# Optimization experiments

Hardware: AMD Instinct MI355X
Metric: run time of the kernel (lower is better)

## Reference

```python
"""Bidirectional hybrid encoder trunk: DEPTH parallel-branch residual layers plus a final RMSNorm.

Each layer: h = RMSNorm(x); ONE combined input projection of h whose columns are split among
  branch A: HGRN2 gated linear recurrence with state expansion (8 heads, 128x128 state per head),
            one forward and one backward chunkwise scan with separate forget gates and lower bounds,
            summed, per-head RMSNorm, times a SiLU gate path;
  branch B: chunked spatial gating unit (gMLP), u * (W_s v + b) with a full (bidirectional) 128x128
            position-mixing matrix per channel group over chunks of 128 positions, times a SiLU gate path;
  two per-channel sigmoid merge gates computed from h.
Branches are projected to D_MODEL, merged as sigmoid(g_A)*P_A(y_A) + sigmoid(g_B)*P_B(y_B), passed
through ONE output projection and added to the residual stream.

Input  x: (BATCH, SEQ, D_MODEL) float32.  Output: (BATCH, SEQ, D_MODEL).
"""
import jax, jax.numpy as jnp
from jax import lax

D_MODEL = 1024
BATCH = 8
SEQ = 4096
DEPTH = 4

HGRN_KDIM = 128
HGRN_VDIM = 128
HGRN_HEADS = D_MODEL // HGRN_KDIM
HGRN_WIDTH = HGRN_HEADS * HGRN_KDIM
GLA_CHUNK = 64
SG_CHUNK = 128
SG_GROUP_CH = 128
SG_GROUPS = D_MODEL // SG_GROUP_CH
SG_WIDTH = SG_GROUPS * SG_GROUP_CH
IN_SPLITS = (HGRN_WIDTH, HGRN_WIDTH, HGRN_WIDTH, HGRN_WIDTH, HGRN_WIDTH,
             SG_WIDTH, SG_WIDTH, SG_WIDTH, D_MODEL, D_MODEL)
IN_WIDTH = 5 * HGRN_WIDTH + 3 * SG_WIDTH + 2 * D_MODEL
RMS_EPS = 1e-6
LN_EPS = 1e-5
LB_FLOOR = 1e-20


def _rmsnorm(x, w, eps=RMS_EPS):
    xf = x.astype(jnp.float32)
    y = xf * lax.rsqrt(jnp.mean(xf * xf, axis=-1, keepdims=True) + eps)
    return (y * w.astype(jnp.float32)).astype(x.dtype)


def _layernorm(x, w, b, eps=LN_EPS):
    xf = x.astype(jnp.float32)
    mu = jnp.mean(xf, axis=-1, keepdims=True)
    var = jnp.mean(jnp.square(xf - mu), axis=-1, keepdims=True)
    y = (xf - mu) * lax.rsqrt(var + eps)
    return (y * w.astype(jnp.float32) + b.astype(jnp.float32)).astype(x.dtype)


def _gla_chunked(q, k, v, log_f):
    """S_t = diag(f_t) S_{t-1} + k_t v_t^T ; o_t = S_t^T q_t, chunkwise.
    q, k, log_f: (B, H, S, dk); v: (B, H, S, dv); returns (B, H, S, dv)."""
    b, h, s, dk = q.shape
    dv = v.shape[-1]
    n = s // GLA_CHUNK

    def to_chunks(t):
        return jnp.moveaxis(t.reshape(b, h, n, GLA_CHUNK, t.shape[-1]), 2, 0)

    qc, kc, vc = to_chunks(q), to_chunks(k), to_chunks(v)
    gc = jnp.cumsum(to_chunks(log_f), axis=-2)
    mask = jnp.tril(jnp.ones((GLA_CHUNK, GLA_CHUNK), dtype=bool))[:, :, None]

    def step(state, xs):
        qb, kb, vb, gb = xs
        diff = gb[..., :, None, :] - gb[..., None, :, :]
        decay = jnp.where(mask, jnp.exp(jnp.where(mask, diff, 0.0)), 0.0)
        attn = jnp.einsum('bhtd,bhsd,bhtsd->bhts', qb, kb, decay)
        o = jnp.einsum('bhts,bhsv->bhtv', attn, vb)
        o = o + jnp.einsum('bhtd,bhdv->bhtv', qb * jnp.exp(gb), state)
        g_last = gb[..., -1:, :]
        k_dec = kb * jnp.exp(g_last - gb)
        state = state * jnp.exp(g_last[..., 0, :])[..., None] + jnp.einsum('bhsd,bhsv->bhdv', k_dec, vb)
        return state, o

    state0 = jnp.zeros((b, h, dk, dv), jnp.float32)
    _, outs = lax.scan(step, state0, (qc, kc, vc, gc))
    return jnp.moveaxis(outs, 0, 2).reshape(b, h, s, dv)


def _hgrn2_forget(f_raw, lb):
    """f = lb + (1 - lb) * sigmoid(z); returns (k = 1 - f, log f) in float32."""
    z = f_raw.astype(jnp.float32)
    k = (1.0 - lb) * jax.nn.sigmoid(-z)
    log_f = jnp.logaddexp(jnp.log(jnp.maximum(lb, LB_FLOOR)),
                          jnp.log1p(-lb) + jax.nn.log_sigmoid(z))
    return k, log_f


def _hgrn2_branch(q_raw, ffwd_raw, fbwd_raw, i_raw, g_raw, lb_fwd, lb_bwd, gnorm_w):
    """Bidirectional HGRN2 with output group norm and SiLU gate. Inputs (B,S,HGRN_WIDTH)."""
    b, s, _ = q_raw.shape

    def heads(t):
        return t.reshape(b, s, HGRN_HEADS, -1).transpose(0, 2, 1, 3).astype(jnp.float32)

    def flip(t):
        return jnp.flip(t, axis=2)

    q = heads(jax.nn.silu(q_raw)) * (HGRN_KDIM ** -0.5)
    v = heads(i_raw)
    k_f, g_f = _hgrn2_forget(ffwd_raw, lb_fwd)
    k_b, g_b = _hgrn2_forget(fbwd_raw, lb_bwd)
    o_fwd = _gla_chunked(q, heads(k_f), v, heads(g_f))
    o_bwd = flip(_gla_chunked(flip(q), flip(heads(k_b)), flip(v), flip(heads(g_b))))
    o = (o_fwd + o_bwd).transpose(0, 2, 1, 3)
    o = _rmsnorm(o, gnorm_w).reshape(b, s, HGRN_HEADS * HGRN_VDIM)
    return (o * jax.nn.silu(g_raw.astype(jnp.float32))).astype(q_raw.dtype)


def _spatial_gating_branch(u_raw, v_raw, g_raw, ln_w, ln_b, w_s, b_s):
    """gMLP spatial gating over chunks of SG_CHUNK positions, per channel group, with SiLU gate."""
    b, s, _ = u_raw.shape
    u = jax.nn.gelu(u_raw)
    v = _layernorm(jax.nn.gelu(v_raw), ln_w, ln_b)
    vc = v.reshape(b, s // SG_CHUNK, SG_CHUNK, SG_GROUPS, SG_GROUP_CH)
    mixed = jnp.einsum('gts,bnsgc->bntgc', w_s, vc) + b_s.T[None, None, :, :, None]
    return u * mixed.reshape(b, s, SG_WIDTH) * jax.nn.silu(g_raw)


def setup_inputs(seed: int = 0) -> dict:
    key = jax.random.key(seed)
    ks = jax.random.split(key, 16)
    f32 = jnp.float32
    x = jax.random.normal(ks[0], (BATCH, SEQ, D_MODEL), f32)
    norm_w = 1.0 + 0.05 * jax.random.normal(ks[1], (DEPTH, D_MODEL), f32)
    w_in = jax.random.normal(ks[2], (DEPTH, D_MODEL, IN_WIDTH), f32) * D_MODEL ** -0.5
    lower_bounds = 0.1 * jax.random.normal(ks[3], (DEPTH, 2, HGRN_WIDTH), f32)
    gnorm_w = 1.0 + 0.05 * jax.random.normal(ks[4], (DEPTH, HGRN_VDIM), f32)
    ln_w = 1.0 + 0.05 * jax.random.normal(ks[5], (DEPTH, SG_WIDTH), f32)
    ln_b = 0.02 * jax.random.normal(ks[6], (DEPTH, SG_WIDTH), f32)
    w_s = jax.random.normal(ks[7], (DEPTH, SG_GROUPS, SG_CHUNK, SG_CHUNK), f32) * SG_CHUNK ** -0.5
    b_s = 1.0 + 0.1 * jax.random.normal(ks[8], (DEPTH, SG_GROUPS, SG_CHUNK), f32)
    w_proj_a = jax.random.normal(ks[9], (DEPTH, HGRN_WIDTH, D_MODEL), f32) * HGRN_WIDTH ** -0.5
    w_proj_b = jax.random.normal(ks[10], (DEPTH, SG_WIDTH, D_MODEL), f32) * SG_WIDTH ** -0.5
    w_out = jax.random.normal(ks[11], (DEPTH, D_MODEL, D_MODEL), f32) * D_MODEL ** -0.5
    final_norm_w = 1.0 + 0.05 * jax.random.normal(ks[12], (D_MODEL,), f32)
    return {"x": x, "norm_w": norm_w, "w_in": w_in, "lower_bounds": lower_bounds,
            "gnorm_w": gnorm_w, "ln_w": ln_w, "ln_b": ln_b, "w_s": w_s, "b_s": b_s,
            "w_proj_a": w_proj_a, "w_proj_b": w_proj_b, "w_out": w_out,
            "final_norm_w": final_norm_w}


def reference(x, norm_w, w_in, lower_bounds, gnorm_w, ln_w, ln_b, w_s, b_s,
              w_proj_a, w_proj_b, w_out, final_norm_w):
    lb = jax.nn.softmax(lower_bounds.astype(jnp.float32), axis=0)
    lb = jnp.cumsum(lb, axis=0) - lb[0]
    split_points = []
    acc = 0
    for size in IN_SPLITS[:-1]:
        acc += size
        split_points.append(acc)
    for layer in range(DEPTH):
        h = _rmsnorm(x, norm_w[layer])
        proj = jnp.einsum('bsd,de->bse', h, w_in[layer])
        (q_raw, ffwd_raw, fbwd_raw, i_raw, ga_raw,
         u_raw, v_raw, gb_raw, ma_raw, mb_raw) = jnp.split(proj, split_points, axis=-1)
        y_a = _hgrn2_branch(q_raw, ffwd_raw, fbwd_raw, i_raw, ga_raw,
                            lb[layer, 0], lb[layer, 1], gnorm_w[layer])
        y_b = _spatial_gating_branch(u_raw, v_raw, gb_raw, ln_w[layer], ln_b[layer],
                                     w_s[layer], b_s[layer])
        merged = (jax.nn.sigmoid(ma_raw) * jnp.einsum('bsw,wd->bsd', y_a, w_proj_a[layer])
                  + jax.nn.sigmoid(mb_raw) * jnp.einsum('bsw,wd->bsd', y_b, w_proj_b[layer]))
        x = x + jnp.einsum('bsd,de->bse', merged, w_out[layer])
    return _rmsnorm(x, final_norm_w)
```

## Files before the change

### kernel.hip

```cpp
#include <hip/hip_runtime.h>
#include <hip/hip_cooperative_groups.h>
#include <cstdio>
namespace cg = cooperative_groups;

#define LAS __attribute__((address_space(3)))
#define DI __device__ __forceinline__
typedef unsigned short bf16_t;
typedef short bf16x8 __attribute__((ext_vector_type(8)));
typedef float f32x4 __attribute__((ext_vector_type(4)));
typedef float f32x2 __attribute__((ext_vector_type(2)));
typedef float f32x16 __attribute__((ext_vector_type(16)));
typedef unsigned u32x4 __attribute__((ext_vector_type(4)));
typedef unsigned u32x2 __attribute__((ext_vector_type(2)));
typedef __bf16 bf16v2 __attribute__((ext_vector_type(2)));

constexpr int D = 1024, SEQ = 4096, MH = 16384, M_ALL = 32768, DEPTH = 4, NIN = 10240;
constexpr int LDS_BYTES = 163840;
constexpr float LOG2E = 1.4426950408889634f;
constexpr size_t ARR = (size_t)MH * D;

constexpr size_t WS_WIN = 1ull << 20;
constexpr size_t WS_WA = WS_WIN + (size_t)NIN * D * 2;
constexpr size_t WS_WB = WS_WA + (size_t)D * D * 2;
constexpr size_t WS_WO = WS_WB + (size_t)D * D * 2;
constexpr size_t WS_H = WS_WO + (size_t)D * D * 2;
constexpr size_t WS_OUT9 = WS_H + (size_t)M_ALL * D * 2;
constexpr size_t WS_OF = WS_OUT9 + 9 * ARR * 2;
constexpr size_t WS_X = WS_OF + 2 * ARR * 2;
constexpr size_t WS_AC = WS_X + (size_t)64 * 32 * 16384 * 2;
constexpr size_t WS_ST = WS_AC + (size_t)64 * 32 * 128 * 4;
constexpr size_t WS_LBT = WS_ST + (size_t)MH * 8;
constexpr size_t WS_END = WS_LBT + 4096 * 4;

DI unsigned pk2(float lo, float hi) { f32x2 v = {lo, hi}; bf16v2 r = __builtin_convertvector(v, bf16v2); return __builtin_bit_cast(unsigned, r); }
DI float bflo(unsigned w) { return __uint_as_float(w << 16); }
DI float bfhi(unsigned w) { return __uint_as_float(w & 0xffff0000u); }
DI float fexp2(float x) { return __builtin_amdgcn_exp2f(x); }
DI float frcp(float x) { return __builtin_amdgcn_rcpf(x); }
DI float sigmoidf_(float x) { return frcp(1.0f + fexp2(-x * LOG2E)); }
DI float siluf_(float x) { return x * sigmoidf_(x); }
DI float geluf_(float x) { const float t = x + 0.044715f * x * x * x; return x * frcp(1.0f + fexp2(-2.3022082f * t)); }
DI float wave_sum(float v) {
#pragma unroll
    for (int o = 1; o < 64; o <<= 1) v += __shfl_xor(v, o);
    return v;
}
#define LDS_WAIT() asm volatile("s_waitcnt lgkmcnt(0)" ::: "memory")
template <int CTRL, int ROWMASK, bool BC> DI float dpp_f(float x) { return __int_as_float(__builtin_amdgcn_update_dpp(0, __float_as_int(x), CTRL, ROWMASK, 0xf, BC)); }
DI int opaque_tid() { int t = threadIdx.x; asm volatile("" : "+v"(t)); return t; }


#define XB_TMO      128
#define XB_XCNT(j)  (256  + 64 * (j))
#define XB_XSUB(j)  (1280 + 64 * (j))
#define XB_XGEN(j)  (2304 + 64 * (j))
#define XB_TOP      3328
#define XB_TOPGEN   3392
#define XCD_BAR_WORDS 3456
#define XB_SPIN_CAP (1u << 18)
DI unsigned xb_ld(unsigned* p)              { return __hip_atomic_load(p, __ATOMIC_RELAXED, __HIP_MEMORY_SCOPE_AGENT); }
DI unsigned xb_add(unsigned* p, unsigned v) { return __hip_atomic_fetch_add(p, v, __ATOMIC_RELAXED, __HIP_MEMORY_SCOPE_AGENT); }
DI unsigned xb_xcc_id() { return (unsigned)__builtin_amdgcn_s_getreg((3 << 11) | 20) & 0xFu; }
#define XB_SPIN(cond, bar) do { unsigned _sp = 0; while (cond) { __builtin_amdgcn_s_sleep(1); \
    if ((++_sp & 255u) == 0u) { if (xb_ld(&(bar)[XB_TMO])) break; if (_sp > XB_SPIN_CAP) { atomicAdd(&(bar)[XB_TMO], 1u); break; } } } } while (0)
struct XcdBarrier { unsigned* bar; unsigned x; volatile LAS unsigned* st; };
DI XcdBarrier xcd_barrier_post(unsigned* bar, volatile LAS unsigned* st) {
    XcdBarrier b; b.bar = bar; b.x = xb_xcc_id(); b.st = st;
    if (threadIdx.x == 0) (void)xb_add(&bar[XB_XCNT(b.x)], 1u);
    return b;
}
DI void xcd_barrier_complete(unsigned* bar, unsigned x, unsigned& nloc, unsigned& nx) {
    const unsigned G = gridDim.x * gridDim.y * gridDim.z;
    unsigned sum, cnt, mine, sp = 0u;
    for (;;) {
        sum = 0u; cnt = 0u; mine = 0u;
#pragma unroll
        for (unsigned j = 0; j < 16; ++j) { const unsigned c = xb_ld(&bar[XB_XCNT(j)]); sum += c; cnt += (c > 0u) ? 1u : 0u; mine = (j == x) ? c : mine; }
        if (sum == G) break;
        __builtin_amdgcn_s_sleep(1);
        if ((++sp & 255u) == 0u) { if (xb_ld(&bar[XB_TMO])) break; if (sp > XB_SPIN_CAP) { atomicAdd(&bar[XB_TMO], 1u); break; } }
    }
    nloc = mine > 0u ? mine : 1u; nx = cnt > 0u ? cnt : 1u;
}
DI void xcd_barrier(const XcdBarrier& b) {
    asm volatile("s_waitcnt vmcnt(0)" ::: "memory");
    __syncthreads();
    if (threadIdx.x == 0) {
        unsigned* bar = b.bar;
        __builtin_amdgcn_s_waitcnt(0);
        unsigned nloc = b.st[0], nx = b.st[1];
        if (nloc == 0u) { xcd_barrier_complete(bar, b.x, nloc, nx); b.st[0] = nloc; b.st[1] = nx; }
        const unsigned old = xb_add(&bar[XB_XSUB(b.x)], 1u);
        const unsigned gen = old / nloc;
        if (old + 1u == (gen + 1u) * nloc) {
            __builtin_amdgcn_fence(__ATOMIC_RELEASE, "agent");
            asm volatile("s_waitcnt vmcnt(0)" ::: "memory");
            const unsigned og = xb_add(&bar[XB_TOP], 1u);
            const unsigned tg = og / nx;
            if (og + 1u == (tg + 1u) * nx) xb_add(&bar[XB_TOPGEN], 1u);
            else XB_SPIN(xb_ld(&bar[XB_TOPGEN]) == tg, bar);
            __builtin_amdgcn_fence(__ATOMIC_ACQUIRE, "agent");
            xb_add(&bar[XB_XGEN(b.x)], 1u);
            asm volatile("s_waitcnt vmcnt(0)" ::: "memory");
        } else {
            XB_SPIN(xb_ld(&bar[XB_XGEN(b.x)]) == gen, bar);
            __builtin_amdgcn_fence(__ATOMIC_ACQUIRE, "agent");
            asm volatile("s_waitcnt vmcnt(0)" ::: "memory");
        }
    }
    __syncthreads();
}

namespace pg8 {
constexpr int BM = 256, BK = 64, HALF = 128, HTB = HALF * BK * 2, STAGE_BYTES = 8 * HTB, NXCD = 8, WGM = 8;
DI int lds_byte(int r, int c) { const int st = (r >> 4) * 2 + (c >> 5), rr = r & 15, cc = c & 31, ob = rr * 64 + cc * 2; return st * 1024 + (ob ^ (((ob >> 9) & 1) << 5)); }
DI void stage_rc(int b, int& R, int& C) { const int st = b / 1024, sb = b % 1024, swz = sb ^ (((sb >> 9) & 1) << 5); R = (st >> 1) * 16 + swz / 64; C = (st & 1) * 32 + (swz % 64) / 2; }
DI int perm32(int rho) { const int n = rho >> 4, i = rho & 15; return 8 * (i >> 2) + 4 * n + (i & 3); }

struct Unit { int pm, pn, sel; };
struct Gemm { const bf16_t* A0; const bf16_t* A1; const bf16_t* B0; const bf16_t* B1; int K; };
struct Order {
    int nM, nN, nwg, G, c, dual;
    DI void init(int M, int N, int G_, int c_, int dual_) { nM = M / BM; nN = N / BM; nwg = nM * nN; G = G_; c = c_; dual = dual_; }
    DI bool next(int i, Unit& u) const {
        const int ti = dual ? (i >> 1) : i; u.sel = dual ? (i & 1) : 0;
        const long L = (long)ti * G + c; if (L >= nwg) return false;
        int wgid = (int)L; { const int q = nwg / NXCD, r = nwg % NXCD, xcd = wgid % NXCD, off = wgid / NXCD; wgid = (xcd < r ? xcd * (q + 1) : r * (q + 1) + (xcd - r) * q) + off; }
        const int nig = WGM * nN, gid = wgid / nig, fm = gid * WGM, gsz = (nM - fm) < WGM ? (nM - fm) : WGM;
        u.pm = fm + ((wgid % nig) % gsz); u.pn = (wgid % nig) / gsz; return true;
    }
};

template <class Epi>
DI void gemm_phase(LAS unsigned char* lds, const Gemm g, const Order& S, const Epi& E) {
    const int tid = opaque_tid(), wid = __builtin_amdgcn_readfirstlane(tid >> 6), lane = tid & 63, wr = wid >> 2, wc = wid & 3, fr = lane & 15, fq = lane >> 4;
    const int K = g.K, nt = K / BK;
    unsigned voffA[2], voffB[2];
#pragma unroll
    for (int i = 0; i < 2; ++i) { int R, C; stage_rc(tid * 16 + i * 8192, R, C); const int Rb = Epi::PERM ? ((R & ~31) + perm32(R & 31)) : R;
        voffA[i] = (unsigned)(R * K + C) * 2u; voffB[i] = (unsigned)(Rb * K + C) * 2u; }
    const size_t kstep = (size_t)(BK * 2);
    const size_t hstep = (size_t)HALF * K * 2;
    const size_t tstep = 2 * hstep;
    const unsigned ldsw = (unsigned)wid * 1024u;
    const int aoff = lds_byte(wr * 64 + fr, fq * 8), boff = lds_byte(wc * 32 + fr, fq * 8);
#define PG8_SA(b, h) (((b) * 2 + (h)) * HTB)
#define PG8_SB(b, h) ((4 + (b) * 2 + (h)) * HTB)
#define PG8_STAGE(bufoff, gbase, voff) do { _Pragma("unroll") for (int _i = 0; _i < 2; ++_i) \
        __builtin_amdgcn_global_load_lds((const unsigned*)((const char*)(gbase) + (voff)[_i]), (LAS unsigned*)(lds + (bufoff) + ldsw + _i * 8192), 16, 0, 0); } while (0)
#define PG8_LDA(dst, b, h) do { _Pragma("unroll") for (int m = 0; m < 4; ++m) _Pragma("unroll") for (int k = 0; k < 2; ++k) dst[m][k] = *(const LAS bf16x8*)(lds + PG8_SA(b, h) + aoff + m * 2048 + k * 1024); } while (0)
#define PG8_LDB(dst, b, h) do { _Pragma("unroll") for (int n = 0; n < 2; ++n) _Pragma("unroll") for (int k = 0; k < 2; ++k) dst[n][k] = *(const LAS bf16x8*)(lds + PG8_SB(b, h) + boff + n * 2048 + k * 1024); } while (0)
#define PG8_MMA(ai, bj, At, Bt) do { __builtin_amdgcn_s_setprio(1); _Pragma("unroll") for (int m = 0; m < 4; ++m) _Pragma("unroll") for (int n = 0; n < 2; ++n) _Pragma("unroll") for (int k = 0; k < 2; ++k) \
        acc[ai][bj][m][n] = __builtin_amdgcn_mfma_f32_16x16x32_bf16(Bt[n][k], At[m][k], acc[ai][bj][m][n], 0, 0, 0); __builtin_amdgcn_s_setprio(0); } while (0)
#define PG8_WAIT_V(n) asm volatile("s_waitcnt vmcnt(" #n ")" ::: "memory")
#define PG8_WAIT_L(n) asm volatile("s_waitcnt lgkmcnt(" #n ")" ::: "memory")
#define PG8_BAR __builtin_amdgcn_s_barrier()
#define PG8_SCHED __builtin_amdgcn_sched_barrier(0)
    Unit cur, nxt; int ui = 0;
    if (!S.next(0, cur)) return;
    f32x4 acc[2][2][4][2];
#pragma unroll
    for (int a = 0; a < 2; ++a)
#pragma unroll
        for (int b = 0; b < 2; ++b)
#pragma unroll
            for (int m = 0; m < 4; ++m)
#pragma unroll
                for (int n = 0; n < 2; ++n) acc[a][b][m][n] = (f32x4){0.f, 0.f, 0.f, 0.f};
    bf16x8 At[4][2], B0[2][2], B1[2][2];
    const char* cA = (const char*)(cur.sel ? g.A1 : g.A0) + (size_t)cur.pm * tstep; const char* cB = (const char*)(cur.sel ? g.B1 : g.B0) + (size_t)cur.pn * tstep;
    PG8_STAGE(PG8_SB(0, 0), cB, voffB); PG8_STAGE(PG8_SB(0, 1), cB + hstep, voffB); PG8_STAGE(PG8_SA(0, 0), cA, voffA); PG8_STAGE(PG8_SA(0, 1), cA + hstep, voffA);
    if (wr == 1) PG8_BAR;
    PG8_WAIT_V(2); PG8_BAR;
    PG8_STAGE(PG8_SB(1, 0), cB + kstep, voffB); PG8_STAGE(PG8_SA(1, 0), cA + kstep, voffA); PG8_STAGE(PG8_SB(1, 1), cB + hstep + kstep, voffB);
    PG8_WAIT_V(6); PG8_BAR;
    for (;;) {
        const bool has_next = S.next(ui + 1, nxt);
        const char* nA = has_next ? (const char*)(nxt.sel ? g.A1 : g.A0) + (size_t)nxt.pm * tstep : cA; const char* nB = has_next ? (const char*)(nxt.sel ? g.B1 : g.B0) + (size_t)nxt.pn * tstep : cB;
        for (int t = 0; t < nt; t += 2) {
            const bool last = (t == nt - 2);
            const char* a1 = cA + (size_t)(t + 1) * kstep;
            const char* a2 = last ? nA : cA + (size_t)(t + 2) * kstep; const char* b2 = last ? nB : cB + (size_t)(t + 2) * kstep;
            const char* a3 = a2 + kstep; const char* b3 = b2 + kstep;
            PG8_LDB(B0, 0, 0); PG8_LDB(B1, 0, 1); PG8_SCHED; PG8_LDA(At, 0, 0); PG8_STAGE(PG8_SA(1, 1), a1 + hstep, voffA);
            PG8_WAIT_V(8); PG8_WAIT_L(0); PG8_BAR; PG8_MMA(0, 0, At, B0); PG8_MMA(0, 1, At, B1); PG8_BAR; PG8_SCHED;
            PG8_LDA(At, 0, 1); PG8_STAGE(PG8_SB(0, 0), b2, voffB); PG8_STAGE(PG8_SB(0, 1), b2 + hstep, voffB); PG8_STAGE(PG8_SA(0, 0), a2, voffA);
            PG8_WAIT_V(8); PG8_WAIT_L(0); PG8_BAR; PG8_MMA(1, 0, At, B0); PG8_MMA(1, 1, At, B1); PG8_BAR; PG8_SCHED;
            PG8_LDB(B0, 1, 0); PG8_LDB(B1, 1, 1); PG8_SCHED; PG8_LDA(At, 1, 0); PG8_STAGE(PG8_SA(0, 1), a2 + hstep, voffA);
            PG8_WAIT_V(8); PG8_WAIT_L(0); PG8_BAR; PG8_MMA(0, 0, At, B0); PG8_MMA(0, 1, At, B1); PG8_BAR; PG8_SCHED;
            PG8_LDA(At, 1, 1); PG8_STAGE(PG8_SB(1, 0), b3, voffB); PG8_STAGE(PG8_SB(1, 1), b3 + hstep, voffB); PG8_STAGE(PG8_SA(1, 0), a3, voffA);
            PG8_WAIT_V(8); PG8_WAIT_L(0); PG8_BAR; PG8_MMA(1, 0, At, B0); PG8_MMA(1, 1, At, B1); PG8_BAR; PG8_SCHED;
        }
        if (wr == 0) PG8_BAR;
        E(acc, cur, wr, wc, fr, fq);
        if (!has_next) break;
#pragma unroll
        for (int a = 0; a < 2; ++a)
#pragma unroll
            for (int b = 0; b < 2; ++b)
#pragma unroll
                for (int m = 0; m < 4; ++m)
#pragma unroll
                    for (int n = 0; n < 2; ++n) acc[a][b][m][n] = (f32x4){0.f, 0.f, 0.f, 0.f};
        cur = nxt; cA = nA; cB = nB; ++ui;
        if (wr == 1) PG8_BAR;
    }
    PG8_WAIT_V(0);
    PG8_BAR;
#undef PG8_SA
#undef PG8_SB
#undef PG8_STAGE
#undef PG8_LDA
#undef PG8_LDB
#undef PG8_MMA
#undef PG8_WAIT_V
#undef PG8_WAIT_L
#undef PG8_BAR
#undef PG8_SCHED
}
}

template <int ACT> DI float act_fn(float x) {
    if (ACT == 0) return x;
    if (ACT == 1) return siluf_(x) * 0.08838834764831845f;
    if (ACT == 2) return siluf_(x);
    if (ACT == 3) return geluf_(x);
    return sigmoidf_(x);
}
template <int ACT> DI void store_act(const f32x4 (&acc)[2][2][4][2], bf16_t* base, int row0, int col0) {
#pragma unroll
    for (int ai = 0; ai < 2; ++ai)
#pragma unroll
        for (int m = 0; m < 4; ++m) { bf16_t* rowp = base + (size_t)(row0 + ai * 128 + m * 16) * D + col0;
#pragma unroll
            for (int bj = 0; bj < 2; ++bj) { const f32x4 v0 = acc[ai][bj][m][0], v1 = acc[ai][bj][m][1];
                u32x4 w; w.x = pk2(act_fn<ACT>(v0[0]), act_fn<ACT>(v0[1])); w.y = pk2(act_fn<ACT>(v0[2]), act_fn<ACT>(v0[3]));
                w.z = pk2(act_fn<ACT>(v1[0]), act_fn<ACT>(v1[1])); w.w = pk2(act_fn<ACT>(v1[2]), act_fn<ACT>(v1[3]));
                *(u32x4*)(rowp + bj * 128) = w; } }
}
struct EpiInProj {
    static constexpr bool PERM = true;
    bf16_t* out9;
    DI void operator()(const f32x4 (&acc)[2][2][4][2], const pg8::Unit& u, int wr, int wc, int fr, int fq) const {
        const int pn = u.pn, row0 = u.pm * 256 + wr * 64 + fr, cl = wc * 32 + 8 * fq;
        if (pn >= 20 && pn < 28) {
            bf16_t* base = out9 + 5 * ARR; const int col0 = 128 * (pn - 20) + cl;
#pragma unroll
            for (int ai = 0; ai < 2; ++ai)
#pragma unroll
                for (int m = 0; m < 4; ++m) { bf16_t* rowp = base + (size_t)(row0 + ai * 128 + m * 16) * D + col0;
                    const f32x4 u0 = acc[ai][0][m][0], u1 = acc[ai][0][m][1], g0 = acc[ai][1][m][0], g1 = acc[ai][1][m][1];
                    u32x4 w; w.x = pk2(geluf_(u0[0]) * siluf_(g0[0]), geluf_(u0[1]) * siluf_(g0[1])); w.y = pk2(geluf_(u0[2]) * siluf_(g0[2]), geluf_(u0[3]) * siluf_(g0[3]));
                    w.z = pk2(geluf_(u1[0]) * siluf_(g1[0]), geluf_(u1[1]) * siluf_(g1[1])); w.w = pk2(geluf_(u1[2]) * siluf_(g1[2]), geluf_(u1[3]) * siluf_(g1[3]));
                    *(u32x4*)rowp = w; }
            return;
        }
        int idx, ct;
        if (pn < 20) { idx = pn >> 2; ct = pn & 3; } else if (pn < 32) { idx = 6; ct = pn - 28; } else { idx = 7 + ((pn - 32) >> 2); ct = (pn - 32) & 3; }
        bf16_t* base = out9 + (size_t)idx * ARR; const int col0 = 256 * ct + cl;
        if (idx == 0) store_act<1>(acc, base, row0, col0);
        else if (idx <= 3) store_act<0>(acc, base, row0, col0);
        else if (idx == 4) store_act<2>(acc, base, row0, col0);
        else if (idx == 6) store_act<3>(acc, base, row0, col0);
        else store_act<4>(acc, base, row0, col0);
    }
};
struct EpiProjAB {
    static constexpr bool PERM = true;
    const bf16_t* SMA; const bf16_t* SMB; bf16_t* MG;
    DI void operator()(const f32x4 (&acc)[2][2][4][2], const pg8::Unit& u, int wr, int wc, int fr, int fq) const {
        const int row0 = u.pm * 256 + wr * 64 + fr, col0 = u.pn * 256 + wc * 32 + 8 * fq;
        const bf16_t* gate = u.sel ? SMB : SMA;
#pragma unroll
        for (int ai = 0; ai < 2; ++ai)
#pragma unroll
            for (int m = 0; m < 4; ++m) { const size_t off = (size_t)(row0 + ai * 128 + m * 16) * D + col0;
#pragma unroll
                for (int bj = 0; bj < 2; ++bj) { const f32x4 v0 = acc[ai][bj][m][0], v1 = acc[ai][bj][m][1];
                    const u32x4 gw = *(const u32x4*)(gate + off + bj * 128);
                    float o[8] = {v0[0] * bflo(gw.x), v0[1] * bfhi(gw.x), v0[2] * bflo(gw.y), v0[3] * bfhi(gw.y), v1[0] * bflo(gw.z), v1[1] * bfhi(gw.z), v1[2] * bflo(gw.w), v1[3] * bfhi(gw.w)};
                    if (u.sel) { const u32x4 tw = *(const u32x4*)(MG + off + bj * 128);
                        o[0] += bflo(tw.x); o[1] += bfhi(tw.x); o[2] += bflo(tw.y); o[3] += bfhi(tw.y); o[4] += bflo(tw.z); o[5] += bfhi(tw.z); o[6] += bflo(tw.w); o[7] += bfhi(tw.w); }
                    u32x4 w; w.x = pk2(o[0], o[1]); w.y = pk2(o[2], o[3]); w.z = pk2(o[4], o[5]); w.w = pk2(o[6], o[7]);
                    *(u32x4*)(MG + off + bj * 128) = w; }
                asm volatile("" ::: "memory"); }
    }
};
struct EpiResid {
    static constexpr bool PERM = false;
    const float* xin; float* out;
    DI void operator()(const f32x4 (&acc)[2][2][4][2], const pg8::Unit& u, int wr, int wc, int fr, int fq) const {
        const int row0 = u.pm * 256 + wr * 64 + fr, col0 = u.pn * 256 + wc * 32 + 4 * fq;
#pragma unroll
        for (int ai = 0; ai < 2; ++ai)
#pragma unroll
            for (int m = 0; m < 4; ++m) { const size_t off = (size_t)(row0 + ai * 128 + m * 16) * D + col0;
#pragma unroll
                for (int bj = 0; bj < 2; ++bj)
#pragma unroll
                    for (int n = 0; n < 2; ++n) { const f32x4 xv = *(const f32x4*)(xin + off + bj * 128 + n * 16); *(f32x4*)(out + off + bj * 128 + n * 16) = xv + acc[ai][bj][m][n]; }
                asm volatile("" ::: "memory"); }
    }
};

DI int src_col(int nv) {
    if (nv < 5120) return nv;
    if (nv < 7168) { const int t = (nv - 5120) >> 8, w = (nv - 5120) & 255; return w < 128 ? 5120 + 128 * t + w : 7168 + 128 * t + (w - 128); }
    if (nv < 8192) return 6144 + (nv - 7168);
    return nv;
}
DI void transpose_item(const float* W, int N, bf16_t* WT, int k0, int nsrc0, int nvirt0, LAS float* scr, int lane) {
#pragma unroll 8
    for (int i = 0; i < 32; ++i) { const int kk = 2 * i + (lane >> 5); scr[kk * 33 + (lane & 31)] = W[(size_t)(k0 + kk) * N + nsrc0 + (lane & 31)]; }
    LDS_WAIT();
    const int c = lane & 7;
#pragma unroll
    for (int j = 0; j < 4; ++j) { const int n = (lane >> 3) + 8 * j; const LAS float* s = scr + (8 * c) * 33 + n;
        u32x4 o; o.x = pk2(s[0 * 33], s[1 * 33]); o.y = pk2(s[2 * 33], s[3 * 33]); o.z = pk2(s[4 * 33], s[5 * 33]); o.w = pk2(s[6 * 33], s[7 * 33]);
        *(u32x4*)(WT + (size_t)(nvirt0 + n) * D + k0 + 8 * c) = o; }
    LDS_WAIT();
}
DI void phase_prep(LAS unsigned char* lds, const float* w_in, const float* wa, const float* wb, const float* wo, unsigned char* ws, int G) {
    const int tid_ = opaque_tid(); const int lane = tid_ & 63, wave = __builtin_amdgcn_readfirstlane(tid_ >> 6);
    LAS float* scr = (LAS float*)(lds + wave * 16384);
    const int gw = blockIdx.x * 8 + wave, NGW = G * 8;
    constexpr int I_IN = 16 * 320, I_P = 16 * 32, PER_L = I_IN + 3 * I_P;
    for (int it = gw; it < PER_L; it += NGW) {
        int r = it;
        if (r < I_IN) { const int kb = r / 320, nb = r % 320; transpose_item(w_in, NIN, (bf16_t*)(ws + WS_WIN), 64 * kb, src_col(32 * nb), 32 * nb, scr, lane); continue; }
        r -= I_IN; const int which = r / I_P; r %= I_P; const int kb = r / 32, nb = r % 32;
        const float* W = (which == 0 ? wa : which == 1 ? wb : wo);
        bf16_t* WT = (bf16_t*)(ws + (which == 0 ? WS_WA : which == 1 ? WS_WB : WS_WO));
        transpose_item(W, D, WT, 64 * kb, 32 * nb, 32 * nb, scr, lane);
    }
}
DI void phase_rms_bf16(const float* x, const float* w, bf16_t* h, int nrows, int G) {
    const int tid_ = opaque_tid(); const int lane = tid_ & 63, wave = __builtin_amdgcn_readfirstlane(tid_ >> 6);
    const int gw = blockIdx.x * 8 + wave, NGW = G * 8;
    f32x4 wv[4];
#pragma unroll
    for (int j = 0; j < 4; ++j) wv[j] = ((const f32x4*)w)[lane + 64 * j];
    for (int m = gw; m < nrows; m += NGW) {
        const f32x4* xr = (const f32x4*)(x + (size_t)m * D) + lane; f32x4 v[4]; float s = 0.f;
#pragma unroll
        for (int j = 0; j < 4; ++j) { v[j] = xr[64 * j]; s += (v[j].x * v[j].x + v[j].y * v[j].y) + (v[j].z * v[j].z + v[j].w * v[j].w); }
        const float rstd = rsqrtf(wave_sum(s) * (1.0f / D) + 1e-6f);
        u32x2* o8 = (u32x2*)(h + (size_t)m * D) + lane;
#pragma unroll
        for (int j = 0; j < 4; ++j) { u32x2 o; o.x = pk2(v[j].x * rstd * wv[j].x, v[j].y * rstd * wv[j].y); o.y = pk2(v[j].z * rstd * wv[j].z, v[j].w * rstd * wv[j].w); o8[64 * j] = o; }
    }
}
DI void phase_final(float* x, const float* w, int nrows, int G) {
    const int tid_ = opaque_tid(); const int lane = tid_ & 63, wave = __builtin_amdgcn_readfirstlane(tid_ >> 6);
    const int gw = blockIdx.x * 8 + wave, NGW = G * 8;
    f32x4 wv[4];
#pragma unroll
    for (int j = 0; j < 4; ++j) wv[j] = ((const f32x4*)w)[lane + 64 * j];
    for (int m = gw; m < nrows; m += NGW) {
        f32x4* xr = (f32x4*)(x + (size_t)m * D) + lane; f32x4 v[4]; float s = 0.f;
#pragma unroll
        for (int j = 0; j < 4; ++j) { v[j] = xr[64 * j]; s += (v[j].x * v[j].x + v[j].y * v[j].y) + (v[j].z * v[j].z + v[j].w * v[j].w); }
        const float rstd = rsqrtf(wave_sum(s) * (1.0f / D) + 1e-6f);
#pragma unroll
        for (int j = 0; j < 4; ++j) xr[64 * j] = v[j] * rstd * wv[j];
    }
}
#define MFMA32(a, b, c) __builtin_amdgcn_mfma_f32_32x32x16_bf16((a), (b), (c), 0, 0, 0)
struct S1Regs { u32x4 q0, q1, z0, z1, v0, v1; };
DI size_t s1_rowoff(int it, int sub, int j) {
    const int sc = it & 31, dir = (it >> 5) & 1, h = (it >> 6) & 7, b = it >> 9, p = 64 * sub + j;
    return ((size_t)b * SEQ + sc * 128 + (dir ? 127 - p : p)) * D + h * 128;
}
DI void s1_load(S1Regs& R, const bf16_t* Q, const bf16_t* Z, const bf16_t* Iv, int it, int sub, int tid) {
    const size_t off = s1_rowoff(it, sub, tid >> 3) + 16 * (tid & 7);
    const bf16_t* zp = Z + (size_t)((it >> 5) & 1) * ARR;
    R.q0 = *(const u32x4*)(Q + off); R.q1 = *(const u32x4*)(Q + off + 8);
    R.z0 = *(const u32x4*)(zp + off); R.z1 = *(const u32x4*)(zp + off + 8);
    R.v0 = *(const u32x4*)(Iv + off); R.v1 = *(const u32x4*)(Iv + off + 8);
}
DI void phase_s1(LAS unsigned char* lds, const bf16_t* Q, bf16_t* Z, const bf16_t* Iv, bf16_t* O, bf16_t* X, float* AC, const float* LBT, int G) {
    const int tid = opaque_tid(), lane = tid & 63, wave = __builtin_amdgcn_readfirstlane(tid >> 6);
    const int r = lane & 31, hh = lane >> 5, j8 = tid >> 3, cg8 = tid & 7;
    LAS bf16_t* TQ = (LAS bf16_t*)(lds);
    LAS bf16_t* TV = (LAS bf16_t*)(lds + 17408);
    LAS bf16_t* TZ = (LAS bf16_t*)(lds + 34816);
    LAS bf16_t* QS = (LAS bf16_t*)(lds + 52224);
    LAS bf16_t* KSA = (LAS bf16_t*)(lds + 69632);
    LAS bf16_t* KSB = (LAS bf16_t*)(lds + 87040);
    LAS bf16_t* KHT = (LAS bf16_t*)(lds + 104448);
    LAS bf16_t* VT = (LAS bf16_t*)(lds + 122880);
    LAS float* TA = (LAS float*)(lds + 157696);
    LAS float* AA = TA + 128;
    LAS float* AB = TA + 256;
    LAS bf16_t* PS = TV;
    S1Regs R;
    int it = blockIdx.x;
    if (it < 2048) s1_load(R, Q, Z, Iv, it, 0, tid);
    __syncthreads();
    for (; it < 2048; it += G) {
        const int sc = it & 31, dir = (it >> 5) & 1, h = (it >> 6) & 7, b = it >> 9, seq = (b * 8 + h) * 2 + dir;
        f32x16 DA[2];
#pragma unroll
        for (int sub = 0; sub < 2; ++sub) {
            *(LAS u32x4*)(TQ + j8 * 136 + 16 * cg8) = R.q0; *(LAS u32x4*)(TQ + j8 * 136 + 16 * cg8 + 8) = R.q1;
            *(LAS u32x4*)(TZ + j8 * 136 + 16 * cg8) = R.z0; *(LAS u32x4*)(TZ + j8 * 136 + 16 * cg8 + 8) = R.z1;
            *(LAS u32x4*)(TV + j8 * 136 + 16 * cg8) = R.v0; *(LAS u32x4*)(TV + j8 * 136 + 16 * cg8 + 8) = R.v1;
            __syncthreads();
            {
                const float* lp = LBT + dir * 2048 + h * 128 + 16 * wave;
                const u32x4 z0 = *(const LAS u32x4*)(TZ + lane * 136 + 16 * wave), z1 = *(const LAS u32x4*)(TZ + lane * 136 + 16 * wave + 8);
                const u32x4 q0 = *(const LAS u32x4*)(TQ + lane * 136 + 16 * wave), q1 = *(const LAS u32x4*)(TQ + lane * 136 + 16 * wave + 8);
                const u32x4 v0 = *(const LAS u32x4*)(TV + lane * 136 + 16 * wave), v1 = *(const LAS u32x4*)(TV + lane * 136 + 16 * wave + 8);
// ... 125 lines not shown
                for (int ks = 0; ks < 4; ++ks) { if (ks < 2 * (tn + 1)) { const bf16x8 a = *(const LAS bf16x8*)(VT + (32 * vt + r) * 136 + 64 * sub + 16 * ks + 8 * hh), bb = *(const LAS bf16x8*)(PS + (32 * tn + r) * 136 + 64 * sub + 16 * ks + 8 * hh); acc = MFMA32(a, bb, acc); } }
                LAS bf16_t* op = QS + (32 * tn + r) * 136 + 32 * vt + 4 * hh;
#pragma unroll
                for (int g = 0; g < 4; ++g) *(LAS u32x2*)(op + 8 * g) = (u32x2){pk2(acc[4 * g], acc[4 * g + 1]), pk2(acc[4 * g + 2], acc[4 * g + 3])};
            }
            __syncthreads();
            {
                bf16_t* op = O + (size_t)dir * ARR + s1_rowoff(it, sub, j8) + 16 * cg8;
                *(u32x4*)op = *(const LAS u32x4*)(QS + j8 * 136 + 16 * cg8); *(u32x4*)(op + 8) = *(const LAS u32x4*)(QS + j8 * 136 + 16 * cg8 + 8);
            }
        }
    }
}
DI void phase_lnstats(const bf16_t* GV, f32x2* STATS, int G) {
    const int tid_ = opaque_tid(); const int lane = tid_ & 63, wave = __builtin_amdgcn_readfirstlane(tid_ >> 6);
    const int gw = blockIdx.x * 8 + wave, NGW = G * 8;
    for (int m = gw; m < MH; m += NGW) {
        const bf16_t* p = GV + (size_t)m * D + 16 * lane;
        const u32x4 a0 = *(const u32x4*)p, a1 = *(const u32x4*)(p + 8);
        const unsigned aw[8] = {a0.x, a0.y, a0.z, a0.w, a1.x, a1.y, a1.z, a1.w};
        float s1 = 0.f, s2 = 0.f;
#pragma unroll
        for (int w = 0; w < 8; ++w) { const float x0 = bflo(aw[w]), x1 = bfhi(aw[w]); s1 += x0 + x1; s2 += x0 * x0 + x1 * x1; }
        s1 = wave_sum(s1); s2 = wave_sum(s2);
        const float mean = s1 * (1.0f / D), var = fmaxf(s2 * (1.0f / D) - mean * mean, 0.f);
        if (lane == 0) STATS[m] = (f32x2){mean, rsqrtf(var + 1e-5f)};
    }
}
DI void phase_s2(bf16_t* X, const float* AC, int G) {
    const int tid = opaque_tid();
    for (int gid = blockIdx.x * 512 + tid; gid < 64 * 2048; gid += G * 512) {
        const int seq = gid >> 11, e = gid & 2047, d0 = (e & 15) * 8, dir = seq & 1;
        bf16_t* xp = X + (size_t)seq * 32 * 16384 + (size_t)(e >> 4) * 128 + d0;
        const float* ap = AC + (size_t)seq * 32 * 128 + d0;
        float S[8];
#pragma unroll
        for (int i = 0; i < 8; ++i) S[i] = 0.f;
        for (int st = 0; st < 32; st += 4) {
            u32x4 dv[4]; f32x4 a0[4], a1[4];
#pragma unroll
            for (int u = 0; u < 4; ++u) { const int c = dir ? 31 - (st + u) : st + u; dv[u] = *(const u32x4*)(xp + (size_t)c * 16384); a0[u] = *(const f32x4*)(ap + c * 128); a1[u] = *(const f32x4*)(ap + c * 128 + 4); }
#pragma unroll
            for (int u = 0; u < 4; ++u) { const int c = dir ? 31 - (st + u) : st + u;
                *(u32x4*)(xp + (size_t)c * 16384) = (u32x4){pk2(S[0], S[1]), pk2(S[2], S[3]), pk2(S[4], S[5]), pk2(S[6], S[7])};
                S[0] = a0[u].x * S[0] + bflo(dv[u].x); S[1] = a0[u].y * S[1] + bfhi(dv[u].x); S[2] = a0[u].z * S[2] + bflo(dv[u].y); S[3] = a0[u].w * S[3] + bfhi(dv[u].y);
                S[4] = a1[u].x * S[4] + bflo(dv[u].z); S[5] = a1[u].y * S[5] + bfhi(dv[u].z); S[6] = a1[u].z * S[6] + bflo(dv[u].w); S[7] = a1[u].w * S[7] + bfhi(dv[u].w); }
        }
    }
}
struct S3Regs { u32x4 x[8], q[8]; };
DI void s3_load(S3Regs& R, const bf16_t* QH, const bf16_t* X, int it, int dir, int ts, int vt, int lane) {
    const int c = it & 63, h = (it >> 6) & 7, b = it >> 9;
    const bf16_t* xp = X + ((size_t)((b * 8 + h) * 2 + dir) * 32 + (c >> 1)) * 16384 + (size_t)(32 * vt) * 128 + 8 * lane;
    const bf16_t* qp = QH + (size_t)dir * ARR + ((size_t)b * SEQ + c * 64 + 32 * ts + (lane >> 4)) * D + h * 128 + 8 * (lane & 15);
#pragma unroll
    for (int k = 0; k < 8; ++k) { R.x[k] = *(const u32x4*)(xp + 512 * k); R.q[k] = *(const u32x4*)(qp + (size_t)(4 * k) * D); }
}
DI void phase_s3(LAS unsigned char* lds, const bf16_t* QH, const bf16_t* O, const bf16_t* X, const bf16_t* SGA, const float* gw_, bf16_t* YA, int G) {
    const int tid = opaque_tid(), lane = tid & 63, wave = __builtin_amdgcn_readfirstlane(tid >> 6);
    const int r = lane & 31, hh = lane >> 5, ts = wave >> 2, vt = wave & 3;
    LAS bf16_t* XW = (LAS bf16_t*)(lds + wave * 17408);
    LAS bf16_t* QW = XW + 32 * 136;
    LAS float* SS = (LAS float*)(lds + 8 * 17408);
    S3Regs R;
    int it = blockIdx.x;
    if (it < 2048) s3_load(R, QH, X, it, 0, ts, vt, lane);
    __syncthreads();
    for (; it < 2048; it += G) {
        const int c = it & 63, h = (it >> 6) & 7, b = it >> 9;
        const size_t row = (size_t)b * SEQ + c * 64 + 32 * ts + r;
        const size_t ooff = row * D + h * 128 + 32 * vt + 4 * hh;
        u32x2 ef[4], eb[4], es[4];
        f32x16 acc;
#pragma unroll
        for (int i = 0; i < 16; ++i) acc[i] = 0.f;
#pragma unroll
        for (int dir = 0; dir < 2; ++dir) {
#pragma unroll
            for (int k = 0; k < 8; ++k) { const int id = 64 * k + lane; *(LAS u32x4*)(XW + (id >> 4) * 136 + 8 * (id & 15)) = R.x[k]; *(LAS u32x4*)(QW + (id >> 4) * 136 + 8 * (id & 15)) = R.q[k]; }
            asm volatile("" ::: "memory");
            if (dir == 0) { s3_load(R, QH, X, it, 1, ts, vt, lane);
#pragma unroll
                for (int g = 0; g < 4; ++g) { ef[g] = *(const u32x2*)(O + ooff + 8 * g); eb[g] = *(const u32x2*)(O + ARR + ooff + 8 * g); es[g] = *(const u32x2*)(SGA + ooff + 8 * g); } }
            else if (it + G < 2048) s3_load(R, QH, X, it + G, 0, ts, vt, lane);
#pragma unroll
            for (int ks = 0; ks < 8; ++ks) { const bf16x8 a = *(const LAS bf16x8*)(XW + r * 136 + 16 * ks + 8 * hh), bb = *(const LAS bf16x8*)(QW + r * 136 + 16 * ks + 8 * hh); acc = MFMA32(a, bb, acc); }
        }
        float o[16]; float ss = 0.f;
#pragma unroll
        for (int g = 0; g < 4; ++g) { const u32x2 f = ef[g], bk = eb[g];
            o[4 * g] = acc[4 * g] + bflo(f.x) + bflo(bk.x); o[4 * g + 1] = acc[4 * g + 1] + bfhi(f.x) + bfhi(bk.x); o[4 * g + 2] = acc[4 * g + 2] + bflo(f.y) + bflo(bk.y); o[4 * g + 3] = acc[4 * g + 3] + bfhi(f.y) + bfhi(bk.y); }
#pragma unroll
        for (int i = 0; i < 16; ++i) ss += o[i] * o[i];
        ss += __shfl_xor(ss, 32);
        __syncthreads();
        if (hh == 0) SS[(32 * ts + r) * 4 + vt] = ss;
        __syncthreads();
        const f32x4 s4 = *(const LAS f32x4*)(SS + (32 * ts + r) * 4);
        const float rstd = rsqrtf((s4.x + s4.y + s4.z + s4.w) * (1.0f / 128.0f) + 1e-6f);
#pragma unroll
        for (int g = 0; g < 4; ++g) { const u32x2 sg = es[g]; const f32x4 gv = *(const f32x4*)(gw_ + 32 * vt + 8 * g + 4 * hh);
            *(u32x2*)(YA + ooff + 8 * g) = (u32x2){pk2(o[4 * g] * rstd * gv.x * bflo(sg.x), o[4 * g + 1] * rstd * gv.y * bfhi(sg.x)), pk2(o[4 * g + 2] * rstd * gv.z * bflo(sg.y), o[4 * g + 3] * rstd * gv.w * bfhi(sg.y))}; }
    }
}

DI void phase_spatial(LAS unsigned char* lds, const bf16_t* GV, bf16_t* UG, const f32x2* STATS, const float* ln_w, const float* ln_b, const float* w_s, const float* b_s, int G) {
    const int tid = opaque_tid(), lane = tid & 63, wave = __builtin_amdgcn_readfirstlane(tid >> 6);
    const int r = lane & 31, hh = lane >> 5;
    LAS bf16_t* VL = (LAS bf16_t*)(lds);
    LAS bf16_t* WS = (LAS bf16_t*)(lds + 34816);
    for (int it = blockIdx.x; it < 1024; it += G) {
        const int g = it & 7, n = (it >> 3) & 31, b = it >> 8;
        const size_t rowbase = (size_t)b * SEQ + (size_t)n * 128;
        __syncthreads();
        {
            const int s = tid >> 2, cq = tid & 3; const f32x2 st = STATS[rowbase + s];
            const bf16_t* p = GV + (rowbase + s) * D + 128 * g + 32 * cq;
#pragma unroll
            for (int q = 0; q < 4; ++q) { const u32x4 a = *(const u32x4*)(p + 8 * q); const unsigned aw[4] = {a.x, a.y, a.z, a.w};
                const f32x4 w0 = *(const f32x4*)(ln_w + 128 * g + 32 * cq + 8 * q), w1 = *(const f32x4*)(ln_w + 128 * g + 32 * cq + 8 * q + 4);
                const f32x4 c0 = *(const f32x4*)(ln_b + 128 * g + 32 * cq + 8 * q), c1 = *(const f32x4*)(ln_b + 128 * g + 32 * cq + 8 * q + 4);
                const float wv[8] = {w0.x, w0.y, w0.z, w0.w, w1.x, w1.y, w1.z, w1.w}, bv[8] = {c0.x, c0.y, c0.z, c0.w, c1.x, c1.y, c1.z, c1.w};
#pragma unroll
                for (int w = 0; w < 4; ++w) { const float y0 = (bflo(aw[w]) - st.x) * st.y * wv[2 * w] + bv[2 * w], y1 = (bfhi(aw[w]) - st.x) * st.y * wv[2 * w + 1] + bv[2 * w + 1];
                    const unsigned pk = pk2(y0, y1); const int cc = 32 * cq + 8 * q + 2 * w;
                    VL[cc * 136 + s] = (bf16_t)(pk & 0xffffu); VL[(cc + 1) * 136 + s] = (bf16_t)(pk >> 16); } }
            const int t = tid >> 2, sq = tid & 3; const float* wp = w_s + ((size_t)g * 128 + t) * 128 + 32 * sq;
#pragma unroll
            for (int q = 0; q < 4; ++q) { const f32x4 x0 = *(const f32x4*)(wp + 8 * q), x1 = *(const f32x4*)(wp + 8 * q + 4);
                *(LAS u32x4*)(WS + t * 136 + 32 * sq + 8 * q) = (u32x4){pk2(x0.x, x0.y), pk2(x0.z, x0.w), pk2(x1.x, x1.y), pk2(x1.z, x1.w)}; }
        }
        __syncthreads();
        {
            const int cm = wave & 3;
#pragma unroll
            for (int tt = 0; tt < 2; ++tt) {
                const int tn = 2 * (wave >> 2) + tt;
                f32x16 acc;
#pragma unroll
                for (int i = 0; i < 16; ++i) acc[i] = 0.f;
#pragma unroll
                for (int ks = 0; ks < 8; ++ks) { const bf16x8 a = *(const LAS bf16x8*)(VL + (32 * cm + r) * 136 + 16 * ks + 8 * hh), bb = *(const LAS bf16x8*)(WS + (32 * tn + r) * 136 + 16 * ks + 8 * hh); acc = MFMA32(a, bb, acc); }
                const int t = 32 * tn + r; const float bias = b_s[g * 128 + t];
                bf16_t* up = UG + (rowbase + t) * D + 128 * g + 32 * cm + 4 * hh;
#pragma unroll
                for (int q = 0; q < 4; ++q) { const u32x2 uw = *(const u32x2*)(up + 8 * q);
                    *(u32x2*)(up + 8 * q) = (u32x2){pk2(bflo(uw.x) * (acc[4 * q] + bias), bfhi(uw.x) * (acc[4 * q + 1] + bias)), pk2(bflo(uw.y) * (acc[4 * q + 2] + bias), bfhi(uw.y) * (acc[4 * q + 3] + bias))}; }
            }
        }
    }
}

struct Args { const float* in[13]; float* out; unsigned char* ws; int ph_lo, ph_hi; };
constexpr int NPH = 4 * 13 + 1;

__global__ void __launch_bounds__(512, 2) mega(Args a) {
    extern __shared__ __attribute__((aligned(16))) unsigned char shm[];
    LAS unsigned char* lds = (LAS unsigned char*)shm;
    cg::grid_group grid = cg::this_grid();
    const int G = gridDim.x, blk = blockIdx.x;
    unsigned char* ws = a.ws;
    const float* x0 = a.in[0];
    bf16_t* Hb = (bf16_t*)(ws + WS_H); bf16_t* out9 = (bf16_t*)(ws + WS_OUT9);
    bf16_t* Qb = out9, *ZFb = out9 + ARR, *Ib = out9 + 3 * ARR, *SGAb = out9 + 4 * ARR, *UGb = out9 + 5 * ARR, *GVb = out9 + 6 * ARR, *SMAb = out9 + 7 * ARR, *SMBb = out9 + 8 * ARR;
    bf16_t* OFb = (bf16_t*)(ws + WS_OF); bf16_t* Xb = (bf16_t*)(ws + WS_X); float* ACb = (float*)(ws + WS_AC); f32x2* STb = (f32x2*)(ws + WS_ST);
    bf16_t* MGb = Qb;
    volatile LAS unsigned* bst = (volatile LAS unsigned*)(lds + LDS_BYTES - 16);
    if (threadIdx.x < 4) bst[threadIdx.x] = 0u;
    if (blk == 0) for (int i = threadIdx.x; i < XCD_BAR_WORDS; i += 512) ((unsigned*)ws)[i] = 0u;
    __syncthreads();
    XcdBarrier xb; xb.bar = (unsigned*)ws; xb.x = 0; xb.st = bst;
    for (int ph = a.ph_lo; ph < a.ph_hi; ++ph) {
        if (ph == a.ph_lo + 1) { grid.sync(); xb = xcd_barrier_post((unsigned*)ws, bst); }
        else if (ph > a.ph_lo + 1) xcd_barrier(xb);
        if (ph == NPH - 1) { phase_final(a.out, a.in[12], M_ALL, G); continue; }
        const int l = ph / 13, rr = ph % 13;
        const float* xin = (l == 0) ? x0 : a.out;
        if (rr == 0) {
            phase_prep(lds, a.in[2] + (size_t)l * D * NIN, a.in[9] + (size_t)l * D * D, a.in[10] + (size_t)l * D * D, a.in[11] + (size_t)l * D * D, ws, G);
            phase_rms_bf16(xin, a.in[1] + l * D, Hb, M_ALL, G);
            if (blk == 0) {
                float* LBT = (float*)(ws + WS_LBT);
                for (int i = threadIdx.x; i < 2048; i += 512) { const float* lp = a.in[3] + i;
                    const float v0 = lp[0], v1 = lp[2048], v2 = lp[4096], v3 = lp[6144], mx = fmaxf(fmaxf(v0, v1), fmaxf(v2, v3));
                    const float e0 = __expf(v0 - mx), e1 = __expf(v1 - mx), e2 = __expf(v2 - mx), e3 = __expf(v3 - mx);
                    float lb = 0.f; if (l >= 1) lb += e1; if (l >= 2) lb += e2; if (l >= 3) lb += e3;
                    lb = lb / (e0 + e1 + e2 + e3);
                    LBT[(i >> 10) * 2048 + (i & 1023)] = fmaxf(lb, 1e-20f); LBT[(i >> 10) * 2048 + 1024 + (i & 1023)] = 1.0f - lb; }
            }
            continue;
        }
        const int hf = (rr - 1) / 6, k = (rr - 1) % 6;
        bf16_t* Hh = Hb + (size_t)hf * ARR;
        if (k == 0) {
            pg8::Gemm g{Hh, Hh, (const bf16_t*)(ws + WS_WIN), (const bf16_t*)(ws + WS_WIN), D};
            pg8::Order S; S.init(MH, NIN, G, blk, 0);
            EpiInProj E{out9};
            pg8::gemm_phase<EpiInProj>(lds, g, S, E);
        } else if (k == 1) {
            phase_lnstats(GVb, STb, G);
            phase_s1(lds, Qb, ZFb, Ib, OFb, Xb, ACb, (const float*)(ws + WS_LBT), G);
        } else if (k == 2) {
            if (blk & 1) phase_s2(Xb, ACb, G);
            phase_spatial(lds, GVb, UGb, STb, a.in[5] + l * D, a.in[6] + l * D, a.in[7] + (size_t)l * 8 * 128 * 128, a.in[8] + l * 8 * 128, G);
            if (!(blk & 1)) phase_s2(Xb, ACb, G);
        } else if (k == 3) {
            phase_s3(lds, ZFb, OFb, Xb, SGAb, a.in[4] + l * 128, Hh, G);
        } else if (k == 4) {
            pg8::Gemm g{Hh, UGb, (const bf16_t*)(ws + WS_WA), (const bf16_t*)(ws + WS_WB), D};
            pg8::Order S; S.init(MH, D, G, blk, 1);
            EpiProjAB E{SMAb, SMBb, MGb};
            pg8::gemm_phase<EpiProjAB>(lds, g, S, E);
        } else {
            pg8::Gemm g{MGb, MGb, (const bf16_t*)(ws + WS_WO), (const bf16_t*)(ws + WS_WO), D};
            pg8::Order S; S.init(MH, D, G, blk, 0);
            EpiResid E{xin + (size_t)hf * ARR, a.out + (size_t)hf * ARR};
            pg8::gemm_phase<EpiResid>(lds, g, S, E);
        }
    }
}


extern "C" void kernel_launch(void* const* d_in, const int* in_sizes, int n_in, void* d_out, int out_size, void* d_ws, size_t ws_size, hipStream_t stream) {
    static int grid = 0;
    if (grid == 0) {
        if (n_in != 13 || ws_size < WS_END) { fprintf(stderr, "kernel_launch: unexpected inputs (n_in %d, ws %zu, need %zu)\n", n_in, ws_size, (size_t)WS_END); grid = -1; return; }
        int dev = 0, cus = 0, per_cu = 0;
        hipGetDevice(&dev); hipDeviceGetAttribute(&cus, hipDeviceAttributeMultiprocessorCount, dev);
        if (hipFuncSetAttribute((const void*)mega, hipFuncAttributeMaxDynamicSharedMemorySize, LDS_BYTES) != hipSuccess) { fprintf(stderr, "kernel_launch: hipFuncSetAttribute failed\n"); grid = -1; return; }
        if (hipOccupancyMaxActiveBlocksPerMultiprocessor(&per_cu, (const void*)mega, 512, LDS_BYTES) != hipSuccess || per_cu < 1) { fprintf(stderr, "kernel_launch: occupancy query gave %d\n", per_cu); per_cu = 1; }
        (void)hipGetLastError();
        grid = cus * 1;
        fprintf(stderr, "kernel_launch: cus %d per_cu %d grid %d\n", cus, per_cu, grid);
    }
    if (grid < 0) return;
    Args a{};
    for (int i = 0; i < 13; ++i) a.in[i] = (const float*)d_in[i];
    a.out = (float*)d_out; a.ws = (unsigned char*)d_ws; a.ph_lo = 0; a.ph_hi = NPH;
    void* args[] = {&a};
    hipError_t e = hipLaunchCooperativeKernel((const void*)mega, dim3(grid), dim3(512), args, LDS_BYTES, stream);
    if (e != hipSuccess) fprintf(stderr, "kernel_launch: cooperative launch failed: %s (grid %d)\n", hipGetErrorString(e), grid);
}
```

Before: 6.445 ms.

## Batch projAB and output GEMMs across both sequence halves per layer

Moves the UG, SMA and SMB buffers into a new two-half workspace region so they survive across the two half-batch passes. The branch projection GEMM and the output GEMM then run once per layer over all 32768 rows instead of once per half. This cuts the phases per layer from 13 to 11, removing grid barriers and giving larger GEMMs with better tile utilisation. The cost is extra workspace memory and a merged buffer (out9) that is larger than one half's reuse footprint.

```diff
diff --git a/kernel.hip b/kernel.hip
--- a/kernel.hip
+++ b/kernel.hip
@@ -25,7 +25,8 @@
 constexpr size_t WS_WO = WS_WB + (size_t)D * D * 2;
 constexpr size_t WS_H = WS_WO + (size_t)D * D * 2;
 constexpr size_t WS_OUT9 = WS_H + (size_t)M_ALL * D * 2;
-constexpr size_t WS_OF = WS_OUT9 + 9 * ARR * 2;
+constexpr size_t WS_G3 = WS_OUT9 + 6 * ARR * 2;
+constexpr size_t WS_OF = WS_G3 + 6 * ARR * 2;
 constexpr size_t WS_X = WS_OF + 2 * ARR * 2;
 constexpr size_t WS_AC = WS_X + (size_t)64 * 32 * 16384 * 2;
 constexpr size_t WS_ST = WS_AC + (size_t)64 * 32 * 128 * 4;
@@ -240,11 +241,11 @@
 }
 struct EpiInProj {
     static constexpr bool PERM = true;
-    bf16_t* out9;
+    bf16_t* out9; bf16_t* g3;
     DI void operator()(const f32x4 (&acc)[2][2][4][2], const pg8::Unit& u, int wr, int wc, int fr, int fq) const {
         const int pn = u.pn, row0 = u.pm * 256 + wr * 64 + fr, cl = wc * 32 + 8 * fq;
         if (pn >= 20 && pn < 28) {
-            bf16_t* base = out9 + 5 * ARR; const int col0 = 128 * (pn - 20) + cl;
+            bf16_t* base = g3; const int col0 = 128 * (pn - 20) + cl;
 #pragma unroll
             for (int ai = 0; ai < 2; ++ai)
 #pragma unroll
@@ -257,7 +258,7 @@
         }
         int idx, ct;
         if (pn < 20) { idx = pn >> 2; ct = pn & 3; } else if (pn < 32) { idx = 6; ct = pn - 28; } else { idx = 7 + ((pn - 32) >> 2); ct = (pn - 32) & 3; }
-        bf16_t* base = out9 + (size_t)idx * ARR; const int col0 = 256 * ct + cl;
+        bf16_t* base = (idx <= 4) ? out9 + (size_t)idx * ARR : (idx == 6 ? out9 + 5 * ARR : g3 + (size_t)(idx - 6) * 2 * ARR); const int col0 = 256 * ct + cl;
         if (idx == 0) store_act<1>(acc, base, row0, col0);
         else if (idx <= 3) store_act<0>(acc, base, row0, col0);
         else if (idx == 4) store_act<2>(acc, base, row0, col0);
@@ -689,7 +690,8 @@
 }
 
 struct Args { const float* in[13]; float* out; unsigned char* ws; int ph_lo, ph_hi; };
-constexpr int NPH = 4 * 13 + 1;
+constexpr int PPL = 11;
+constexpr int NPH = 4 * PPL + 1;
 
 __global__ void __launch_bounds__(512, 2) mega(Args a) {
     extern __shared__ __attribute__((aligned(16))) unsigned char shm[];
@@ -699,9 +701,9 @@
     unsigned char* ws = a.ws;
     const float* x0 = a.in[0];
     bf16_t* Hb = (bf16_t*)(ws + WS_H); bf16_t* out9 = (bf16_t*)(ws + WS_OUT9);
-    bf16_t* Qb = out9, *ZFb = out9 + ARR, *Ib = out9 + 3 * ARR, *SGAb = out9 + 4 * ARR, *UGb = out9 + 5 * ARR, *GVb = out9 + 6 * ARR, *SMAb = out9 + 7 * ARR, *SMBb = out9 + 8 * ARR;
+    bf16_t* Qb = out9, *ZFb = out9 + ARR, *Ib = out9 + 3 * ARR, *SGAb = out9 + 4 * ARR, *GVb = out9 + 5 * ARR;
+    bf16_t* g3 = (bf16_t*)(ws + WS_G3); bf16_t* UGf = g3, *SMAf = g3 + 2 * ARR, *SMBf = g3 + 4 * ARR;
     bf16_t* OFb = (bf16_t*)(ws + WS_OF); bf16_t* Xb = (bf16_t*)(ws + WS_X); float* ACb = (float*)(ws + WS_AC); f32x2* STb = (f32x2*)(ws + WS_ST);
-    bf16_t* MGb = Qb;
     volatile LAS unsigned* bst = (volatile LAS unsigned*)(lds + LDS_BYTES - 16);
     if (threadIdx.x < 4) bst[threadIdx.x] = 0u;
     if (blk == 0) for (int i = threadIdx.x; i < XCD_BAR_WORDS; i += 512) ((unsigned*)ws)[i] = 0u;
@@ -711,7 +713,7 @@
         if (ph == a.ph_lo + 1) { grid.sync(); xb = xcd_barrier_post((unsigned*)ws, bst); }
         else if (ph > a.ph_lo + 1) xcd_barrier(xb);
         if (ph == NPH - 1) { phase_final(a.out, a.in[12], M_ALL, G); continue; }
-        const int l = ph / 13, rr = ph % 13;
+        const int l = ph / PPL, rr = ph % PPL;
         const float* xin = (l == 0) ? x0 : a.out;
         if (rr == 0) {
             phase_prep(lds, a.in[2] + (size_t)l * D * NIN, a.in[9] + (size_t)l * D * D, a.in[10] + (size_t)l * D * D, a.in[11] + (size_t)l * D * D, ws, G);
@@ -727,12 +729,13 @@
             }
             continue;
         }
-        const int hf = (rr - 1) / 6, k = (rr - 1) % 6;
+        const int hf = (rr <= 8) ? (rr - 1) / 4 : 0, k = (rr <= 8) ? (rr - 1) % 4 : rr - 5;
         bf16_t* Hh = Hb + (size_t)hf * ARR;
+        bf16_t* UGb = UGf + (size_t)hf * ARR;
         if (k == 0) {
             pg8::Gemm g{Hh, Hh, (const bf16_t*)(ws + WS_WIN), (const bf16_t*)(ws + WS_WIN), D};
             pg8::Order S; S.init(MH, NIN, G, blk, 0);
-            EpiInProj E{out9};
+            EpiInProj E{out9, g3 + (size_t)hf * ARR};
             pg8::gemm_phase<EpiInProj>(lds, g, S, E);
         } else if (k == 1) {
             phase_lnstats(GVb, STb, G);
@@ -744,14 +747,14 @@
         } else if (k == 3) {
             phase_s3(lds, ZFb, OFb, Xb, SGAb, a.in[4] + l * 128, Hh, G);
         } else if (k == 4) {
-            pg8::Gemm g{Hh, UGb, (const bf16_t*)(ws + WS_WA), (const bf16_t*)(ws + WS_WB), D};
-            pg8::Order S; S.init(MH, D, G, blk, 1);
-            EpiProjAB E{SMAb, SMBb, MGb};
+            pg8::Gemm g{Hb, UGf, (const bf16_t*)(ws + WS_WA), (const bf16_t*)(ws + WS_WB), D};
+            pg8::Order S; S.init(M_ALL, D, G, blk, 1);
+            EpiProjAB E{SMAf, SMBf, out9};
             pg8::gemm_phase<EpiProjAB>(lds, g, S, E);
         } else {
-            pg8::Gemm g{MGb, MGb, (const bf16_t*)(ws + WS_WO), (const bf16_t*)(ws + WS_WO), D};
-            pg8::Order S; S.init(MH, D, G, blk, 0);
-            EpiResid E{xin + (size_t)hf * ARR, a.out + (size_t)hf * ARR};
+            pg8::Gemm g{out9, out9, (const bf16_t*)(ws + WS_WO), (const bf16_t*)(ws + WS_WO), D};
+            pg8::Order S; S.init(M_ALL, D, G, blk, 0);
+            EpiResid E{xin, a.out};
             pg8::gemm_phase<EpiResid>(lds, g, S, E);
         }
     }
```

After: 6.346 ms. No clear change (-1.5%).
